# Kernel tuning notes

Hardware: AMD Instinct MI355X
Metric: run time of the kernel (lower is better)

Reference implementation:

```python
import math
import numpy as np
import jax
import jax.numpy as jnp
from jax import lax

D_MODEL = 1024
BATCH = 2
SEQ = 16384
DEPTH = 2

GRID_W = 64
CTX_LEN = 256
N_MIXERS = 4
GROUP_WIDTH = D_MODEL // N_MIXERS
MIX_WIDTH = N_MIXERS * GROUP_WIDTH
HEAD_DIM = 64
D_FF = 4 * D_MODEL
EPS = 1e-6
NEG_INF = -1e30
ROPE_BASE = 10000.0

DA_HEADS = GROUP_WIDTH // HEAD_DIM
DA_QK_DIM = HEAD_DIM // 2
DA_V_DIM = HEAD_DIM
DA_Q_BLOCK = 128
HG_HEADS = 4
HG_DK = GROUP_WIDTH // HG_HEADS
HG_DV = GROUP_WIDTH // HG_HEADS
HG_CHUNK = 64
NA_HEADS = GROUP_WIDTH // HEAD_DIM
NA_KH = 8
NA_KW = 16
NA_Q_BLOCK_W = 16
NA_BAND_W = 2 * NA_KW
SW_HEADS = GROUP_WIDTH // HEAD_DIM
SW_KV_HEADS = 2
SW_GROUPS = SW_HEADS // SW_KV_HEADS
SW_WINDOW = 128
SW_BLOCK = 128

IN_SIZES = (GROUP_WIDTH, GROUP_WIDTH, GROUP_WIDTH,
            GROUP_WIDTH, GROUP_WIDTH, GROUP_WIDTH, GROUP_WIDTH, GROUP_WIDTH,
            GROUP_WIDTH, GROUP_WIDTH, GROUP_WIDTH,
            SW_HEADS * HEAD_DIM, SW_KV_HEADS * HEAD_DIM, SW_KV_HEADS * HEAD_DIM)
IN_COLS = sum(IN_SIZES)


def rmsnorm(x, g):
    xf = x.astype(jnp.float32)
    y = xf * lax.rsqrt(jnp.mean(xf * xf, axis=-1, keepdims=True) + EPS)
    return (y * g.astype(jnp.float32)).astype(x.dtype)


def split_heads(x, n_heads, head_dim):
    b, s, _ = x.shape
    return x.reshape(b, s, n_heads, head_dim).transpose(0, 2, 1, 3)


def merge_heads(x):
    b, n, s, d = x.shape
    return x.transpose(0, 2, 1, 3).reshape(b, s, n * d)


def split_cols(p):
    idx = np.cumsum(IN_SIZES)[:-1].tolist()
    return jnp.split(p, idx, axis=-1)


def axial_rope_tables(n_tokens, rot_dim, dtype):
    t = jnp.arange(n_tokens, dtype=jnp.int32)
    row = (t // GRID_W).astype(jnp.float32)
    col = (t % GRID_W).astype(jnp.float32)
    axis_dim = rot_dim // 2
    inv_freq = ROPE_BASE ** (-jnp.arange(0, axis_dim, 2, dtype=jnp.float32) / axis_dim)
    ang_r = row[:, None] * inv_freq
    ang_c = col[:, None] * inv_freq
    return tuple(a.astype(dtype) for a in (jnp.cos(ang_r), jnp.sin(ang_r), jnp.cos(ang_c), jnp.sin(ang_c)))


def rotate(x, cos, sin):
    x1, x2 = jnp.split(x, 2, axis=-1)
    return jnp.concatenate([x1 * cos - x2 * sin, x1 * sin + x2 * cos], axis=-1)


def apply_axial_rope(x, tables):
    cos_r, sin_r, cos_c, sin_c = tables
    x_row, x_col = jnp.split(x, 2, axis=-1)
    return jnp.concatenate([rotate(x_row, cos_r, sin_r), rotate(x_col, cos_c, sin_c)], axis=-1)


def adaln_params(cond, w_mod, b_mod):
    return jnp.split(jax.nn.silu(cond) @ w_mod + b_mod, 6, axis=-1)


def modulate(x, g, shift, scale):
    return rmsnorm(x, g) * (1.0 + scale) + shift


def squared_relu_mlp(h, w1, w2):
    return jnp.square(jax.nn.relu(h @ w1)) @ w2


def diff_attention(lat, ctx, q_gain, k_gain, lam_vecs, sub_gain, lam_init, rope_tabs, need_ctx):
    q_l, k_l, v_l = lat
    q_c, k_c, v_c = ctx

    def qk(x, gain, rope):
        b, s, _ = x.shape
        x = rmsnorm(split_heads(x, 2 * DA_HEADS, DA_QK_DIM), gain)
        if rope:
            x = apply_axial_rope(x, rope_tabs)
        return x.reshape(b, DA_HEADS, 2, s, DA_QK_DIM)

    ql, kl = qk(q_l, q_gain, True), qk(k_l, k_gain, True)
    kc = qk(k_c, k_gain, False)
    vl, vc = split_heads(v_l, DA_HEADS, DA_V_DIM), split_heads(v_c, DA_HEADS, DA_V_DIM)
    k_all = jnp.concatenate([kc, kl], axis=3)
    v_all = jnp.concatenate([vc, vl], axis=2)
    lv = lam_vecs.astype(jnp.float32)
    lam = jnp.exp(jnp.sum(lv[0] * lv[1])) - jnp.exp(jnp.sum(lv[2] * lv[3])) + lam_init
    scale = DA_QK_DIM ** -0.5

    def attend(q, k, v):
        s = jnp.einsum('bhmqd,bhmkd->bhmqk', q, k).astype(jnp.float32) * scale
        a = jax.nn.softmax(s, axis=-1)
        a = a[:, :, 0] - lam * a[:, :, 1]
        return jnp.einsum('bhqk,bhkd->bhqd', a.astype(v.dtype), v)

    def finish(o):
        return merge_heads(rmsnorm(o, sub_gain) * (1.0 - lam_init))

    b, _, _, s, _ = ql.shape
    nb = s // DA_Q_BLOCK
    qb = ql.reshape(b, DA_HEADS, 2, nb, DA_Q_BLOCK, DA_QK_DIM).transpose(3, 0, 1, 2, 4, 5)
    o = lax.map(lambda q_blk: attend(q_blk, k_all, v_all), qb)
    o = o.transpose(1, 2, 0, 3, 4).reshape(b, DA_HEADS, s, DA_V_DIM)
    out_c = finish(attend(qk(q_c, q_gain, False), kc, vc)) if need_ctx else None
    return finish(o), out_c


def hgrn2_chunk_scan(q, k, v, log_f, state0, need_out):
    b, h, t, _ = q.shape
    dv = v.shape[-1]
    n = t // HG_CHUNK

    def chunks(a):
        return a.astype(jnp.float32).reshape(b, h, n, HG_CHUNK, a.shape[-1]).transpose(2, 0, 1, 3, 4)

    lower = jnp.tril(jnp.ones((HG_CHUNK, HG_CHUNK), dtype=bool))[:, :, None]

    def step(state, inp):
        qc, kc, vc, gc = inp
        cum = jnp.cumsum(gc, axis=2)
        last = cum[:, :, -1]
        new_state = jnp.exp(last)[..., None] * state + jnp.einsum(
            'bhsk,bhsv->bhkv', kc * jnp.exp(last[:, :, None] - cum), vc)
        if not need_out:
            return new_state, None
        o_inter = jnp.einsum('bhtk,bhkv->bhtv', qc * jnp.exp(cum), state)
        rel = jnp.where(lower, cum[:, :, :, None, :] - cum[:, :, None, :, :], -jnp.inf)
        scores = jnp.einsum('bhtk,bhsk,bhtsk->bhts', qc, kc, jnp.exp(rel))
        o_intra = jnp.einsum('bhts,bhsv->bhtv', scores, vc)
        return new_state, o_inter + o_intra

    state, out = lax.scan(step, state0.astype(jnp.float32),
                          (chunks(q), chunks(k), chunks(v), chunks(log_f)))
    if need_out:
        out = out.transpose(1, 2, 0, 3, 4).reshape(b, h, t, dv).astype(v.dtype)
    return out, state


def hgrn2_mixer(lat, ctx, lower_bound, out_gain, need_ctx):
    def prep(parts):
        q, i, g, f_fw, f_bw = parts
        dirs = []
        for f, lb in ((f_fw, lower_bound[0]), (f_bw, lower_bound[1])):
            f = lb + (1.0 - lb) * jax.nn.sigmoid(f.astype(jnp.float32))
            dirs.append((split_heads(jnp.log(f), HG_HEADS, HG_DK), split_heads(1.0 - f, HG_HEADS, HG_DK)))
        return split_heads(q, HG_HEADS, HG_DK), split_heads(i, HG_HEADS, HG_DV), g, dirs

    ql, vl, gl, dirs_l = prep(lat)
    qc, vc, gc, dirs_c = prep(ctx)
    b = ql.shape[0]
    zero_state = jnp.zeros((b, HG_HEADS, HG_DK, HG_DV), jnp.float32)
    out_l, out_c = 0.0, 0.0
    for d, flip in enumerate((False, True)):
        rev = (lambda a: jnp.flip(a, axis=2)) if flip else (lambda a: a)
        logf_c, k_c = dirs_c[d]
        logf_l, k_l = dirs_l[d]
        o_c, s_c = hgrn2_chunk_scan(rev(qc), rev(k_c), rev(vc), rev(logf_c), zero_state, need_ctx)
        o_l, _ = hgrn2_chunk_scan(rev(ql), rev(k_l), rev(vl), rev(logf_l), s_c, True)
        out_l = out_l + rev(o_l)
        if need_ctx:
            out_c = out_c + rev(o_c)

    def finish(o, g):
        return merge_heads(rmsnorm(o, out_gain)) * jax.nn.silu(g)

    return finish(out_l, gl), (finish(out_c, gc) if need_ctx else None)


def neighbourhood_attention(lat, ctx, q_gain, k_gain, rpb, need_ctx):
    q_l, k_l, v_l = lat
    q_c, k_c, v_c = ctx
    ql = rmsnorm(split_heads(q_l, NA_HEADS, HEAD_DIM), q_gain)
    kl = rmsnorm(split_heads(k_l, NA_HEADS, HEAD_DIM), k_gain)
    vl = split_heads(v_l, NA_HEADS, HEAD_DIM)
    kc = rmsnorm(split_heads(k_c, NA_HEADS, HEAD_DIM), k_gain)
    vc = split_heads(v_c, NA_HEADS, HEAD_DIM)
    b, h, s, d = ql.shape
    rows = s // GRID_W
    kh = min(NA_KH, rows)
    ncb = GRID_W // NA_Q_BLOCK_W
    scale = d ** -0.5
    q_cols = (jnp.arange(ncb) * NA_Q_BLOCK_W)[:, None] + jnp.arange(NA_Q_BLOCK_W)
    win_start = jnp.clip(q_cols - NA_KW // 2, 0, GRID_W - NA_KW)
    band_start = jnp.clip(jnp.arange(ncb) * NA_Q_BLOCK_W - NA_KW // 2, 0, GRID_W - NA_BAND_W)
    key_cols = band_start[:, None] + jnp.arange(NA_BAND_W)
    kcol = key_cols[:, None, :]
    col_valid = (kcol >= win_start[..., None]) & (kcol < win_start[..., None] + NA_KW)
    dj = jnp.clip(kcol - q_cols[..., None], -(NA_KW - 1), NA_KW - 1) + (NA_KW - 1)
    rpb_cols = rpb.astype(jnp.float32)[:, :, dj]
    row_start = jnp.clip(jnp.arange(rows) - NA_KH // 2, 0, rows - kh)
    kl_g = kl.reshape(b, h, rows, GRID_W, d)
    vl_g = vl.reshape(b, h, rows, GRID_W, d)
    q_rows = ql.reshape(b, h, rows, ncb, NA_Q_BLOCK_W, d).transpose(2, 0, 1, 3, 4, 5)
    n_lat = kh * NA_BAND_W

    def one_row(args):
        r, rs, q = args
        k_band = lax.dynamic_slice_in_dim(kl_g, rs, kh, axis=2)[:, :, :, key_cols]
        v_band = lax.dynamic_slice_in_dim(vl_g, rs, kh, axis=2)[:, :, :, key_cols]
        s_lat = jnp.einsum('bhcqd,bhrckd->bhcqrk', q, k_band).astype(jnp.float32) * scale
        di = rs + jnp.arange(kh) - r + (NA_KH - 1)
        bias = rpb_cols[:, di].transpose(0, 2, 3, 1, 4)
        s_lat = jnp.where(col_valid[:, :, None, :], s_lat + bias, NEG_INF)
        s_ctx = jnp.einsum('bhcqd,bhkd->bhcqk', q, kc).astype(jnp.float32) * scale
        a = jax.nn.softmax(jnp.concatenate(
            [s_lat.reshape(b, h, ncb, NA_Q_BLOCK_W, n_lat), s_ctx], axis=-1), axis=-1).astype(q.dtype)
        a_lat = a[..., :n_lat].reshape(b, h, ncb, NA_Q_BLOCK_W, kh, NA_BAND_W)
        return (jnp.einsum('bhcqrk,bhrckd->bhcqd', a_lat, v_band)
                + jnp.einsum('bhcqk,bhkd->bhcqd', a[..., n_lat:], vc))

    o = lax.map(one_row, (jnp.arange(rows), row_start, q_rows))
    o = o.transpose(1, 2, 0, 3, 4, 5).reshape(b, h, s, d)
    out_c = None
    if need_ctx:
        qc = rmsnorm(split_heads(q_c, NA_HEADS, HEAD_DIM), q_gain)
        sc = jnp.einsum('bhqd,bhkd->bhqk', qc, kc).astype(jnp.float32) * scale
        out_c = merge_heads(jnp.einsum('bhqk,bhkd->bhqd', jax.nn.softmax(sc, axis=-1).astype(vc.dtype), vc))
    return merge_heads(o), out_c


def softmax_with_sink(scores, sink_b):
    sink_col = jnp.broadcast_to(sink_b, scores.shape[:-1] + (1,))
# ... rest of the reference not shown
```

## Files before the change

### kernel.hip

```cpp
#include <hip/hip_runtime.h>
#include <hip/hip_cooperative_groups.h>
#include <cstdio>
#include <cstdint>
namespace cg = cooperative_groups;

#ifndef MULTI_LAUNCH
#define MULTI_LAUNCH 0
#endif

#define DI __device__ __forceinline__
typedef unsigned short bf16_t;
typedef short bf16x8 __attribute__((ext_vector_type(8)));
typedef float f32x16 __attribute__((ext_vector_type(16)));
typedef float f32x4 __attribute__((ext_vector_type(4)));
typedef float f32x2 __attribute__((ext_vector_type(2)));
typedef unsigned u32x4 __attribute__((ext_vector_type(4)));
typedef unsigned u32x2 __attribute__((ext_vector_type(2)));
typedef __bf16 bf16x2_t __attribute__((ext_vector_type(2)));

constexpr int SEQ = 16384, CTX = 256, DM = 1024, TL = 32768, TC = 512, TA = 33280, NP = 3328, DFF = 4096, UA = 16640;
constexpr int NCHUNK = 260;
constexpr float EPS = 1e-6f, LOG2E = 1.4426950408889634f;
constexpr int SMEM_BYTES = 73728;
constexpr int LDS_STRIDE = 144;

#define MFMA32(a, b, c) __builtin_amdgcn_mfma_f32_32x32x16_bf16((a), (b), (c), 0, 0, 0)

DI unsigned pk2(float a, float b) { f32x2 v = {a, b}; return __builtin_bit_cast(unsigned, __builtin_convertvector(v, bf16x2_t)); }
DI float bf_lo(unsigned u) { return __uint_as_float(u << 16); }
DI float bf_hi(unsigned u) { return __uint_as_float(u & 0xffff0000u); }
DI bf16_t tobf(float a) { return (bf16_t)(pk2(a, 0.f) & 0xffffu); }
DI float fexp2(float x) { return __builtin_amdgcn_exp2f(x); }
DI void sum16_nopk(float& acc, const float (&pe)[16]) {
  asm volatile("s_nop 0\n\tv_add_f32 %0, %1, %0\n\tv_add_f32 %0, %2, %0\n\tv_add_f32 %0, %3, %0\n\tv_add_f32 %0, %4, %0\n\t"
               "v_add_f32 %0, %5, %0\n\tv_add_f32 %0, %6, %0\n\tv_add_f32 %0, %7, %0\n\tv_add_f32 %0, %8, %0\n\t"
               "v_add_f32 %0, %9, %0\n\tv_add_f32 %0, %10, %0\n\tv_add_f32 %0, %11, %0\n\tv_add_f32 %0, %12, %0\n\t"
               "v_add_f32 %0, %13, %0\n\tv_add_f32 %0, %14, %0\n\tv_add_f32 %0, %15, %0\n\tv_add_f32 %0, %16, %0"
               : "+v"(acc)
               : "v"(pe[0]), "v"(pe[1]), "v"(pe[2]), "v"(pe[3]), "v"(pe[4]), "v"(pe[5]), "v"(pe[6]), "v"(pe[7]),
                 "v"(pe[8]), "v"(pe[9]), "v"(pe[10]), "v"(pe[11]), "v"(pe[12]), "v"(pe[13]), "v"(pe[14]), "v"(pe[15]));
}
DI float wave_sum(float v) {
#pragma unroll
  for (int o = 32; o > 0; o >>= 1) v += __shfl_xor(v, o);
  return v;
}
DI float wave_max(float v) {
#pragma unroll
  for (int o = 32; o > 0; o >>= 1) v = fmaxf(v, __shfl_xor(v, o));
  return v;
}
DI int ltid() { int t = threadIdx.x & 255; asm volatile("" : "+v"(t)); return t; }
DI int ltid512() { int t = threadIdx.x; asm volatile("" : "+v"(t)); return t; }
DI unsigned xcc_id() { return (unsigned)__builtin_amdgcn_s_getreg((3 << 11) | 20) & 0xFu; }
DI int rowOfU(int b, int u) { return u < CTX ? TL + b * CTX + u : b * SEQ + (u - CTX); }

struct Params {
  const float *x, *c, *ctx, *c_ctx, *w_mod, *b_mod, *norm1_g, *norm2_g, *w_in, *w_out;
  const float *da_q_gain, *da_k_gain, *da_lambda, *da_sub_gain, *hg_lb_logits, *hg_out_gain;
  const float *na_q_gain, *na_k_gain, *na_rpb, *sw_q_gain, *sw_k_gain, *sw_sink, *w_ff1, *w_ff2;
  float* out;
  float* Xc;
  float* mod;
  float* Hdec;
  float* lbtab;
  bf16_t* WinT;
  bf16_t* WoutT;
  bf16_t* W1T;
  bf16_t* W2T;
  bf16_t* H;
  float* HL;
  bf16_t* P;
  bf16_t* MO;
  bf16_t* VtA;
  bf16_t* VtC;
  bf16_t* VtD;
  unsigned* xcnt;
};

DI void phase0(const Params& p, unsigned char* smem, int bid, int nb) {
  const int tid = ltid();
  constexpr int n_mod = 2 * 96;
  constexpr int t_in = 16 * 52, t_out = 16 * 16, t_f1 = 16 * 64, t_f2 = 64 * 16;
  constexpr int per_layer = t_in + t_out + t_f1 + t_f2;
  constexpr int total = n_mod + 2 * per_layer;
  float* fs = (float*)smem;
  if (bid == 0) {
    for (int i = tid; i < 512; i += 256) {
      const float l0 = p.hg_lb_logits[i], l1 = p.hg_lb_logits[512 + i];
      p.lbtab[i] = 0.f;
      p.lbtab[512 + i] = 1.f / (1.f + expf(l0 - l1));
    }
  }
  for (int it = bid; it < total; it += nb) {
    if (it < n_mod) {
      const int l = it / 96, col0 = (it % 96) * 64;
      float* sc = fs;
      float* red = fs + 3072;
      for (int i = tid; i < 3072; i += 256) {
        const int cond = i >> 10, k = i & 1023;
        const float v = cond == 0 ? p.c[k] : (cond == 1 ? p.c[1024 + k] : p.c_ctx[k]);
        sc[i] = v / (1.f + expf(-v));
      }
      __syncthreads();
      const int kg = tid >> 6, j = tid & 63;
      float a0 = 0.f, a1 = 0.f, a2 = 0.f;
      const float* wp = p.w_mod + ((size_t)l * 1024 + kg * 256) * 6144 + col0 + j;
#pragma unroll 8
      for (int k = 0; k < 256; ++k) {
        const float w = wp[(size_t)k * 6144];
        a0 += sc[kg * 256 + k] * w; a1 += sc[1024 + kg * 256 + k] * w; a2 += sc[2048 + kg * 256 + k] * w;
      }
      red[(kg * 3 + 0) * 64 + j] = a0; red[(kg * 3 + 1) * 64 + j] = a1; red[(kg * 3 + 2) * 64 + j] = a2;
      __syncthreads();
      if (tid < 192) {
        const int cond = tid >> 6, jj = tid & 63;
        float s = p.b_mod[l * 6144 + col0 + jj];
#pragma unroll
        for (int g = 0; g < 4; ++g) s += red[(g * 3 + cond) * 64 + jj];
        p.mod[(l * 3 + cond) * 6144 + col0 + jj] = s;
      }
    } else {
      int idx = it - n_mod;
      const int l = idx / per_layer; idx -= l * per_layer;
      const float* src; bf16_t* dst; int K, N;
      if (idx < t_in) { src = p.w_in + (size_t)l * 1024 * NP; dst = p.WinT + (size_t)l * NP * 1024; K = 1024; N = NP; }
      else if (idx < t_in + t_out) { idx -= t_in; src = p.w_out + (size_t)l * 1024 * 1024; dst = p.WoutT + (size_t)l * 1024 * 1024; K = 1024; N = 1024; }
      else if (idx < t_in + t_out + t_f1) { idx -= t_in + t_out; src = p.w_ff1 + (size_t)l * 1024 * DFF; dst = p.W1T + (size_t)l * DFF * 1024; K = 1024; N = DFF; }
      else { idx -= t_in + t_out + t_f1; src = p.w_ff2 + (size_t)l * DFF * 1024; dst = p.W2T + (size_t)l * 1024 * DFF; K = DFF; N = 1024; }
      const int ntn = N >> 6, kt = idx / ntn, nt = idx % ntn, k0 = kt * 64, n0 = nt * 64;
// ... 136 lines not shown
    G_STORE(ra0, rb0, 0);
    __syncthreads();
#pragma unroll 1
    for (int kt = 0; kt < nk; kt += 2) {
      const int k2 = kt + 2 < nk ? kt + 2 : 0, k3 = kt + 3 < nk ? kt + 3 : 1;
      G_LOAD(ra0, rb0, k2);
      G_COMPUTE(0);
      G_STORE(ra1, rb1, 1);
      __syncthreads();
      G_LOAD(ra1, rb1, k3);
      G_COMPUTE(1);
      G_STORE(ra0, rb0, 0);
      __syncthreads();
    }
#pragma unroll
    for (int ni = 0; ni < 2; ++ni)
#pragma unroll
      for (int mi = 0; mi < 2; ++mi) {
        const int m = pm * 128 + wm * 64 + mi * 32 + l31;
#pragma unroll
        for (int g = 0; g < 4; ++g) {
          const int n = pn * 128 + wn * 64 + ni * 32 + 8 * g + 4 * hh;
          f32x4 v = {acc[ni][mi][4 * g], acc[ni][mi][4 * g + 1], acc[ni][mi][4 * g + 2], acc[ni][mi][4 * g + 3]};
          epi(m, n, v);
        }
      }
  }
}

struct EpiResidAtomic {
  static constexpr bool kBf16 = false;
  float* dl; float* dc; const float* gate; int row0;
  DI void operator()(int m, int n, f32x4 v) const {
    const int row = m + row0;
    float* d = row < TL ? dl + (size_t)row * DM : dc + (size_t)(row - TL) * DM;
    const int mi = row < TL ? (row >> 14) : 2;
    const f32x4 g = *(const f32x4*)(gate + mi * 6144 + n);
#pragma unroll
    for (int j = 0; j < 4; ++j) unsafeAtomicAdd(d + n + j, g[j] * v[j]);
  }
};

template <class Epi>
DI void gemm_phase512(const bf16_t* A, const bf16_t* Bt, int mtiles, int ntiles, int K, int Kper, int ksplit, const Epi& epi,
                      unsigned char* smem, int bid, int nb) {
  const int tid = ltid512(), lane = tid & 63, wave = tid >> 6;
  const int wm = wave & 1, wn = wave >> 1, l31 = lane & 31, hh = lane >> 5;
  constexpr int OPB = 256 * LDS_STRIDE;
  unsigned char* As0 = smem;
  unsigned char* Bs0 = smem + 2 * OPB;
  const int nk = Kper >> 6;
  const int ldrow = tid >> 3, ldcol = (tid & 7) * 8;
  const int ntile = mtiles * ntiles, total = ntile * ksplit;
  for (int it = bid; it < total; it += nb) {
    const int tile = it / ksplit, ks = it - tile * ksplit;
    const int band = tile / (8 * ntiles), rr = tile - band * 8 * ntiles;
    const int rib = (mtiles - 8 * band) < 8 ? (mtiles - 8 * band) : 8;
    const int pn = rr / rib, pm = 8 * band + rr % rib;
    const bf16_t* Ap = A + (size_t)(pm * 256 + ldrow) * K + ks * Kper + ldcol;
    const bf16_t* Bp = Bt + (size_t)(pn * 256 + ldrow) * K + ks * Kper + ldcol;
    f32x16 acc[2][4];
#pragma unroll
    for (int a = 0; a < 2; ++a)
#pragma unroll
      for (int b = 0; b < 4; ++b)
#pragma unroll
        for (int i = 0; i < 16; ++i) acc[a][b][i] = 0.f;
    u32x4 ra[4], rb[4];
#define H_LOAD(KT) do { _Pragma("unroll") for (int i = 0; i < 4; ++i) { ra[i] = *(const u32x4*)(Ap + (size_t)i * 64 * K + (KT) * 64); rb[i] = *(const u32x4*)(Bp + (size_t)i * 64 * K + (KT) * 64); } } while (0)
#define H_STORE(BUF) do { unsigned char* Aw = As0 + (BUF) * OPB; unsigned char* Bw = Bs0 + (BUF) * OPB; \
      _Pragma("unroll") for (int i = 0; i < 4; ++i) { *(u32x4*)(Aw + (ldrow + 64 * i) * LDS_STRIDE + ldcol * 2) = ra[i]; *(u32x4*)(Bw + (ldrow + 64 * i) * LDS_STRIDE + ldcol * 2) = rb[i]; } } while (0)
    H_LOAD(0);
    H_STORE(0);
    H_LOAD(1);
    __syncthreads();
#pragma unroll 1
    for (int kt = 0; kt < nk; ++kt) {
      const int buf = kt & 1;
      const int kn = kt + 2 < nk ? kt + 2 : 0;
      const unsigned char* As = As0 + buf * OPB;
      const unsigned char* Bs = Bs0 + buf * OPB;
      unsigned char* Aw = As0 + (buf ^ 1) * OPB;
      unsigned char* Bw = Bs0 + (buf ^ 1) * OPB;
#pragma unroll
      for (int k16 = 0; k16 < 4; ++k16) {
        bf16x8 wf[2], af[4];
#pragma unroll
        for (int i = 0; i < 2; ++i) wf[i] = *(const bf16x8*)(Bs + (wn * 64 + i * 32 + l31) * LDS_STRIDE + (k16 * 16 + 8 * hh) * 2);
#pragma unroll
        for (int i = 0; i < 4; ++i) af[i] = *(const bf16x8*)(As + (wm * 128 + i * 32 + l31) * LDS_STRIDE + (k16 * 16 + 8 * hh) * 2);
#pragma unroll
        for (int ni = 0; ni < 2; ++ni)
#pragma unroll
          for (int mi = 0; mi < 4; ++mi) acc[ni][mi] = MFMA32(wf[ni], af[mi], acc[ni][mi]);
        *(u32x4*)(Aw + (ldrow + 64 * k16) * LDS_STRIDE + ldcol * 2) = ra[k16];
        *(u32x4*)(Bw + (ldrow + 64 * k16) * LDS_STRIDE + ldcol * 2) = rb[k16];
        ra[k16] = *(const u32x4*)(Ap + (size_t)k16 * 64 * K + kn * 64);
        rb[k16] = *(const u32x4*)(Bp + (size_t)k16 * 64 * K + kn * 64);
        __builtin_amdgcn_sched_barrier(0);
      }
      __syncthreads();
    }
    {
      unsigned char* wl = smem + wave * 18432;
      const int m0 = pm * 256 + wm * 128, n0 = pn * 256 + wn * 64;
      if constexpr (Epi::kBf16) {
#pragma unroll
        for (int ni = 0; ni < 2; ++ni)
#pragma unroll
          for (int mi = 0; mi < 4; ++mi)
#pragma unroll
            for (int g = 0; g < 4; ++g) {
              u32x2 w;
              w[0] = pk2(Epi::act(acc[ni][mi][4 * g]), Epi::act(acc[ni][mi][4 * g + 1]));
              w[1] = pk2(Epi::act(acc[ni][mi][4 * g + 2]), Epi::act(acc[ni][mi][4 * g + 3]));
              *(u32x2*)(wl + (mi * 32 + l31) * LDS_STRIDE + (ni * 32 + 8 * g + 4 * hh) * 2) = w;
            }
        asm volatile("" ::: "memory");
#pragma unroll
        for (int i = 0; i < 16; ++i) {
          const int row = (lane >> 3) + 8 * i, ch = lane & 7;
          const u32x4 w = *(const u32x4*)(wl + row * LDS_STRIDE + ch * 16);
          *(u32x4*)(epi.O + (size_t)(m0 + row) * epi.ldc + n0 + ch * 8) = w;
        }
      } else {
#pragma unroll
        for (int half = 0; half < 2; ++half) {
          if (half) asm volatile("" ::: "memory");
#pragma unroll
          for (int ni = 0; ni < 2; ++ni)
#pragma unroll
            for (int mh = 0; mh < 2; ++mh)
#pragma unroll
              for (int g = 0; g < 4; ++g) {
                const int mi = 2 * half + mh;
                f32x4 v = {acc[ni][mi][4 * g], acc[ni][mi][4 * g + 1], acc[ni][mi][4 * g + 2], acc[ni][mi][4 * g + 3]};
                *(f32x4*)(wl + (mh * 32 + l31) * 272 + (ni * 32 + 8 * g + 4 * hh) * 4) = v;
              }
          asm volatile("" ::: "memory");
#pragma unroll
          for (int i = 0; i < 16; ++i) {
            const int row = (lane >> 4) + 4 * i, ch = lane & 15;
            const f32x4 v = *(const f32x4*)(wl + row * 272 + ch * 16);
            epi(m0 + half * 64 + row, n0 + ch * 4, v);
          }
        }
      }
    }
    __syncthreads();
  }
}

DI float hg_lb(const Params& p, int layer, int d, int j) { return p.lbtab[(layer * 2 + d) * 256 + j]; }

DI void prep32_item(const Params& p, int layer, int it) {
  const int idx = it * 256 + ltid();
  const int row = idx >> 4, j = idx & 15, isk = j >> 3, sub = j & 7;
  bf16_t* ptr = p.P + (size_t)row * NP + isk * 256 + sub * 32;
  const float* gain = (isk ? p.da_k_gain : p.da_q_gain) + layer * 32;
  float v[32];
#pragma unroll
  for (int i = 0; i < 4; ++i) {
    const u32x4 w = *(const u32x4*)(ptr + 8 * i);
#pragma unroll
    for (int q = 0; q < 4; ++q) { v[8 * i + 2 * q] = bf_lo(w[q]); v[8 * i + 2 * q + 1] = bf_hi(w[q]); }
  }
  float ss = 0.f;
#pragma unroll
  for (int i = 0; i < 32; ++i) ss += v[i] * v[i];
  const float r = rsqrtf(ss * (1.f / 32.f) + EPS);
#pragma unroll
  for (int i = 0; i < 32; ++i) v[i] = v[i] * r * gain[i];
  if (row < TL) {
    const int t = row & (SEQ - 1);
    const float gr = (float)(t >> 6), gc = (float)(t & 63);
#pragma unroll
    for (int i = 0; i < 8; ++i) {
      constexpr float FRA[8] = {1.f, 0.31622776601683794f, 0.1f, 0.031622776601683794f, 0.01f, 0.0031622776601683794f, 0.001f, 0.00031622776601683794f};
      const float fr = FRA[i];
      const float ar = gr * fr, ac = gc * fr;
      const float cr = __cosf(ar), sr = __sinf(ar), cc = __cosf(ac), sc = __sinf(ac);
      const float x1 = v[i], x2 = v[8 + i];
      v[i] = x1 * cr - x2 * sr; v[8 + i] = x1 * sr + x2 * cr;
      const float y1 = v[16 + i], y2 = v[24 + i];
      v[16 + i] = y1 * cc - y2 * sc; v[24 + i] = y1 * sc + y2 * cc;
    }
  }
  const float qs = isk ? 1.f : (0.17677669529663687f * LOG2E);
#pragma unroll
  for (int i = 0; i < 4; ++i) {
    u32x4 w;
#pragma unroll
    for (int q = 0; q < 4; ++q) w[q] = pk2(v[8 * i + 2 * q] * qs, v[8 * i + 2 * q + 1] * qs);
    *(u32x4*)(ptr + 8 * i) = w;
  }
}

DI void prep64_item(const Params& p, int layer, int it) {
  const int idx = it * 256 + ltid();
  const int row = idx / 14, j = idx % 14;
  int col; const float* gain; bool rope, isq;
  if (j < 4) { col = 2048 + 64 * j; gain = p.na_q_gain; rope = false; isq = true; }
// ... 74 lines not shown
}

DI int hg_row(int b, int d, int n, int pp) {
  if (n < 4) { const int c = d ? 255 - (64 * n + pp) : 64 * n + pp; return TL + b * CTX + c; }
  const int t = d ? SEQ - 1 - (64 * (n - 4) + pp) : 64 * (n - 4) + pp;
  return b * SEQ + t;
}

#define MFMA16(a, b, c) __builtin_amdgcn_mfma_f32_16x16x32_bf16((a), (b), (c), 0, 0, 0)
DI bf16x8 pack8(const f32x4& a, const f32x4& b) {
  u32x4 w; w[0] = pk2(a[0], a[1]); w[1] = pk2(a[2], a[3]); w[2] = pk2(b[0], b[1]); w[3] = pk2(b[2], b[3]);
  return __builtin_bit_cast(bf16x8, w);
}

DI void prefix64(float* cumT, float* psum, int tid, float (&c)[16]) {
  const int k = tid & 63, qd = tid >> 6;
  float* row = cumT + k * 68 + 16 * qd;
#pragma unroll
  for (int i4 = 0; i4 < 4; ++i4) { const f32x4 t = *(const f32x4*)(row + 4 * i4); c[4 * i4] = t[0]; c[4 * i4 + 1] = t[1]; c[4 * i4 + 2] = t[2]; c[4 * i4 + 3] = t[3]; }
#pragma unroll
  for (int i = 1; i < 16; ++i) c[i] += c[i - 1];
  psum[qd * 64 + k] = c[15];
  __syncthreads();
  float off = 0.f;
#pragma unroll
  for (int q = 0; q < 3; ++q) off += (q < qd) ? psum[q * 64 + k] : 0.f;
#pragma unroll
  for (int i = 0; i < 16; ++i) c[i] += off;
#pragma unroll
  for (int i4 = 0; i4 < 4; ++i4) { f32x4 t = {c[4 * i4], c[4 * i4 + 1], c[4 * i4 + 2], c[4 * i4 + 3]}; *(f32x4*)(row + 4 * i4) = t; }
}

DI void hgsum_item(const Params& p, int layer, int it, unsigned char* smem) {
  const int tid = ltid();
  const int n = it % NCHUNK, chain = it / NCHUNK, d = chain & 1, hh = (chain >> 1) & 3, b = chain >> 3;
  float* cumT = (float*)smem;
  float* wT = cumT + 64 * 68;
  float* vT = wT + 64 * 68;
  float* psum = vT + 64 * 68;
  const int pp = tid >> 2, kq = (tid & 3) * 16;
  {
    const int row = hg_row(b, d, n, pp);
    const bf16_t* pr = p.P + (size_t)row * NP;
    const bf16_t* fp = pr + 1536 + d * 256 + hh * 64 + kq;
    const bf16_t* vp = pr + 1024 + hh * 64 + kq;
    const u32x4 f0 = *(const u32x4*)fp, f1 = *(const u32x4*)(fp + 8), v0 = *(const u32x4*)vp, v1 = *(const u32x4*)(vp + 8);
    float fx[16], vx[16];
#pragma unroll
    for (int q = 0; q < 4; ++q) { fx[2 * q] = bf_lo(f0[q]); fx[2 * q + 1] = bf_hi(f0[q]); fx[8 + 2 * q] = bf_lo(f1[q]); fx[8 + 2 * q + 1] = bf_hi(f1[q]);
                                  vx[2 * q] = bf_lo(v0[q]); vx[2 * q + 1] = bf_hi(v0[q]); vx[8 + 2 * q] = bf_lo(v1[q]); vx[8 + 2 * q + 1] = bf_hi(v1[q]); }
#pragma unroll
    for (int j = 0; j < 16; ++j) {
      const float lb = hg_lb(p, layer, d, hh * 64 + kq + j);
      const float sg = 1.f / (1.f + expf(-fx[j]));
      const float f = lb + (1.f - lb) * sg;
      cumT[(kq + j) * 68 + pp] = logf(f) * LOG2E;
      wT[(kq + j) * 68 + pp] = 1.f - f;
      vT[(kq + j) * 68 + pp] = vx[j];
    }
  }
  __syncthreads();
  { float c[16]; prefix64(cumT, psum, tid, c); }
  __syncthreads();
#pragma unroll
  for (int j = 0; j < 16; ++j) {
    const int k = kq + j;
    wT[k * 68 + pp] *= fexp2(cumT[k * 68 + 63] - cumT[k * 68 + pp]);
  }
  __syncthreads();
  {
    const int wv = tid >> 6, lane = tid & 63, lc = lane & 15, lq = lane >> 4;
    f32x4 acc[4];
#pragma unroll
    for (int vt = 0; vt < 4; ++vt) acc[vt] = (f32x4){0.f, 0.f, 0.f, 0.f};
#pragma unroll
    for (int ks = 0; ks < 2; ++ks) {
      const float* ar = wT + (16 * wv + lc) * 68 + 32 * ks + 8 * lq;
      const bf16x8 af = pack8(*(const f32x4*)ar, *(const f32x4*)(ar + 4));
#pragma unroll
      for (int vt = 0; vt < 4; ++vt) {
        const float* br = vT + (16 * vt + lc) * 68 + 32 * ks + 8 * lq;
        const bf16x8 bf = pack8(*(const f32x4*)br, *(const f32x4*)(br + 4));
        acc[vt] = MFMA16(af, bf, acc[vt]);
      }
    }
    float* L = p.HL + ((size_t)(chain * NCHUNK + n)) * 4096;
#pragma unroll
    for (int vt = 0; vt < 4; ++vt)
#pragma unroll
      for (int i = 0; i < 4; ++i) L[(16 * wv + 4 * lq + i) * 64 + 16 * vt + lc] = acc[vt][i];
    if (tid < 64) p.Hdec[(chain * NCHUNK + n) * 64 + tid] = fexp2(cumT[tid * 68 + 63]);
  }
  __syncthreads();
}

DI void prep_phase(const Params& p, int layer, unsigned char* smem, int bid, int nb) {
  constexpr int n_hg = 16 * NCHUNK;
  constexpr int n_vt = 2 * NCHUNK * 10;
  constexpr int n_p32 = TA * 16 / 256;
  constexpr int n_p64 = TA * 14 / 256;
  constexpr int total = n_hg + n_vt + n_p32 + n_p64;
  for (int it = bid; it < total; it += nb) {
    if (it < n_hg) hgsum_item(p, layer, it, smem);
    else if (it < n_hg + n_vt) vt_item(p, it - n_hg, smem);
    else if (it < n_hg + n_vt + n_p32) prep32_item(p, layer, it - n_hg - n_vt);
    else prep64_item(p, layer, it - n_hg - n_vt - n_p32);
  }
}

// ... 253 lines not shown
      *(u32x2*)(op + dv) = w;
    }
}

DI void mix_phase(const Params& p, int layer, unsigned char* smem, unsigned char* smem_all, int bid, int nb, int rrank) {
  const int wave = ltid() >> 6;
  const int n_scan = 256, n_lat = 1024, n_ctx = layer == 0 ? 16 : 0;
  const int e0 = n_scan, e1 = e0 + n_lat, e2 = e1 + n_ctx, e3 = e2 + n_lat, e4 = e3 + n_lat, e5 = e4 + n_ctx, e6 = e5 + n_ctx;
  {
    const int rnb_ = nb >> 1, per_r = (rnb_ >> 3) > 0 ? (rnb_ >> 3) : 1;
    const int bh = rrank / per_r, jj = rrank - bh * per_r;
    if (bh < 8)
      for (int qb = jj; qb < 64; qb += per_r) attnA_block(p, layer, smem_all, bh >> 2, bh & 3, (bh >> 2) * SEQ + qb * 256, 0, UA);
    if (layer == 0)
      for (int j = rrank; j < 8; j += rnb_) attnA_block(p, layer, smem_all, j >> 2, j & 3, TL + (j >> 2) * CTX, 0, CTX);
    __syncthreads();
  }
  float* rpb_lds = (float*)smem;
  for (int i = ltid(); i < 4 * 465; i += 256) rpb_lds[i] = p.na_rpb[layer * 4 * 465 + i] * LOG2E;
  __syncthreads();
  for (int it = 2 * rrank + (bid & 1); it < e6; it += nb) {
    if (it < e0) scan_item(p, it);
    else if (it < e1) {
    } else if (it < e2) {
    } else if (it < e3) {
      const int j = it - e2, qb = j & 127, hq = (j >> 7) & 3, b = j >> 9;
      const int t0 = qb * 128 + wave * 32;
      attn64_wave<1>(p, layer, b, hq, b * SEQ + t0, t0, rpb_lds, smem + 8192 + wave * W64_BYTES);
    } else if (it < e4) {
      const int j = it - e3, qb = j & 127, hq = (j >> 7) & 3, b = j >> 9;
      const int t0 = qb * 128 + wave * 32;
      attn64_wave<0>(p, layer, b, hq, b * SEQ + t0, t0, rpb_lds, smem + 8192 + wave * W64_BYTES);
    } else if (it < e5) {
      const int j = it - e4, qb = j & 1, hq = (j >> 1) & 3, b = j >> 3;
      attn64_wave<3>(p, layer, b, hq, TL + b * CTX + qb * 128 + wave * 32, 0, rpb_lds, smem + 8192 + wave * W64_BYTES);
    } else {
      const int j = it - e5, qb = j & 1, hq = (j >> 1) & 3, b = j >> 3;
      attn64_wave<2>(p, layer, b, hq, TL + b * CTX + qb * 128 + wave * 32, 0, rpb_lds, smem + 8192 + wave * W64_BYTES);
    }
  }
}


template <int D>
DI void hgrn_dir(const Params& p, int layer, unsigned char* smem, int b, int hh, int n, f32x4 (&acc)[4]) {
  const int tid = ltid();
  const int chain = (b * 4 + hh) * 2 + D;
  float* cumT = (float*)smem;
  float* qT = cumT + 64 * 68;
  float* kT = qT + 64 * 68;
  float* vT = kT + 64 * 68;
  float* psum = vT + 64 * 68;
  float kreg[16], qreg[16];
  {
    const int pp = tid >> 2, kq = (tid & 3) * 16;
    const int row = hg_row(b, D, n, pp);
    const bf16_t* pr = p.P + (size_t)row * NP;
    const bf16_t* qp = pr + 768 + hh * 64 + kq;
    const bf16_t* fp = pr + 1536 + D * 256 + hh * 64 + kq;
    const bf16_t* vp = pr + 1024 + hh * 64 + kq;
    const u32x4 q0 = *(const u32x4*)qp, q1 = *(const u32x4*)(qp + 8), f0 = *(const u32x4*)fp, f1 = *(const u32x4*)(fp + 8),
                v0 = *(const u32x4*)vp, v1 = *(const u32x4*)(vp + 8);
    const float* Sg = p.HL + ((size_t)(chain * NCHUNK + n)) * 4096 + tid * 16;
    f32x4 s4[4];
#pragma unroll
    for (int i = 0; i < 4; ++i) s4[i] = *(const f32x4*)(Sg + 4 * i);
    float qx[16], fx[16], vx[16];
#pragma unroll
    for (int q = 0; q < 4; ++q) {
      qx[2 * q] = bf_lo(q0[q]); qx[2 * q + 1] = bf_hi(q0[q]); qx[8 + 2 * q] = bf_lo(q1[q]); qx[8 + 2 * q + 1] = bf_hi(q1[q]);
      fx[2 * q] = bf_lo(f0[q]); fx[2 * q + 1] = bf_hi(f0[q]); fx[8 + 2 * q] = bf_lo(f1[q]); fx[8 + 2 * q + 1] = bf_hi(f1[q]);
      vx[2 * q] = bf_lo(v0[q]); vx[2 * q + 1] = bf_hi(v0[q]); vx[8 + 2 * q] = bf_lo(v1[q]); vx[8 + 2 * q + 1] = bf_hi(v1[q]);
    }
#pragma unroll
    for (int j = 0; j < 16; ++j) {
      const float lb = hg_lb(p, layer, D, hh * 64 + kq + j);
      const float sg = 1.f / (1.f + expf(-fx[j]));
      const float f = lb + (1.f - lb) * sg;
      cumT[(kq + j) * 68 + pp] = logf(f) * LOG2E;
      qT[(kq + j) * 68 + pp] = qx[j];
      qreg[j] = qx[j];
      kreg[j] = 1.f - f;
      vT[(kq + j) * 68 + pp] = vx[j];
      kT[(kq + j) * 68 + pp] = s4[j >> 2][j & 3];
    }
  }
  __syncthreads();
  {
    float c[16];
    prefix64(cumT, psum, tid, c);
    float* qrow = qT + (tid & 63) * 68 + 16 * (tid >> 6);
#pragma unroll
    for (int i4 = 0; i4 < 4; ++i4) {
      f32x4 t = *(const f32x4*)(qrow + 4 * i4);
#pragma unroll
      for (int a = 0; a < 4; ++a) t[a] *= fexp2(c[4 * i4 + a]);
      *(f32x4*)(qrow + 4 * i4) = t;
    }
  }
  __syncthreads();
  const int wv = tid >> 6, lane = tid & 63, lc = lane & 15, lq = lane >> 4;
  const int ppos = D ? 16 * (3 - wv) + 15 - lc : 16 * wv + lc;
  {
#pragma unroll
    for (int ks = 0; ks < 2; ++ks) {
      f32x4 b0, b1;
#pragma unroll
      for (int j = 0; j < 4; ++j) { b0[j] = qT[(32 * ks + 8 * lq + j) * 68 + ppos]; b1[j] = qT[(32 * ks + 8 * lq + 4 + j) * 68 + ppos]; }
      const bf16x8 bf = pack8(b0, b1);
#pragma unroll
      for (int vt = 0; vt < 4; ++vt) {
        const float* ar = kT + (16 * vt + lc) * 68 + 32 * ks + 8 * lq;
        const bf16x8 af = pack8(*(const f32x4*)ar, *(const f32x4*)(ar + 4));
        acc[vt] = MFMA16(af, bf, acc[vt]);
      }
    }
  }
  __syncthreads();
  {
    const int pp = tid >> 2, kq = (tid & 3) * 16;
#pragma unroll
    for (int j = 0; j < 16; ++j) { kT[(kq + j) * 68 + pp] = kreg[j]; qT[(kq + j) * 68 + pp] = qreg[j]; }
  }
  __syncthreads();
  {
    const int I = wv;
    bf16x8 af[2];
    float rf[2][8];
#pragma unroll
    for (int ks = 0; ks < 2; ++ks) {
      f32x4 a0, a1;
#pragma unroll
      for (int j = 0; j < 8; ++j) {
        const int k = 32 * ks + 8 * lq + j;
        rf[ks][j] = cumT[k * 68 + 16 * I];
        const float e = qT[k * 68 + 16 * I + lc] * fexp2(cumT[k * 68 + 16 * I + lc] - rf[ks][j]);
        if (j < 4) a0[j] = e; else a1[j - 4] = e;
      }
// ... 29 lines not shown
  __syncthreads();
  {
#pragma unroll
    for (int ks = 0; ks < 2; ++ks) {
      const float* br = kT + ppos * 68 + 32 * ks + 8 * lq;
      const bf16x8 bf = pack8(*(const f32x4*)br, *(const f32x4*)(br + 4));
#pragma unroll
      for (int vt = 0; vt < 4; ++vt) {
        const float* ar = vT + (16 * vt + lc) * 68 + 32 * ks + 8 * lq;
        const bf16x8 af = pack8(*(const f32x4*)ar, *(const f32x4*)(ar + 4));
        acc[vt] = MFMA16(af, bf, acc[vt]);
      }
    }
  }
  __syncthreads();
}

DI void hgout_phase(const Params& p, int layer, unsigned char* smem, int bid, int nb) {
  const int tid = ltid();
  const int n_lat = 2 * 4 * 256, n_ctx = layer == 0 ? 2 * 4 * 4 : 0;
  for (int it = bid; it < n_lat + n_ctx; it += nb) {
    int b, hh, n0, n1, rowbase;
    if (it < n_lat) { const int m = it & 255; hh = (it >> 8) & 3; b = it >> 10; n0 = 4 + m; n1 = 4 + 255 - m; rowbase = b * SEQ + 64 * m; }
    else { const int j = it - n_lat, mc = j & 3; hh = (j >> 2) & 3; b = j >> 4; n0 = mc; n1 = 3 - mc; rowbase = TL + b * CTX + 64 * mc; }
    f32x4 acc[4];
#pragma unroll
    for (int vt = 0; vt < 4; ++vt) acc[vt] = (f32x4){0.f, 0.f, 0.f, 0.f};
    hgrn_dir<0>(p, layer, smem, b, hh, n0, acc);
    hgrn_dir<1>(p, layer, smem, b, hh, n1, acc);
    const int wv = tid >> 6, lane = tid & 63, lc = lane & 15, lq = lane >> 4;
    const int row = rowbase + 16 * wv + lc;
    float ss = 0.f;
#pragma unroll
    for (int vt = 0; vt < 4; ++vt)
#pragma unroll
      for (int i = 0; i < 4; ++i) ss += acc[vt][i] * acc[vt][i];
    ss += __shfl_xor(ss, 16); ss += __shfl_xor(ss, 32);
    const float r = rsqrtf(ss * (1.f / 64.f) + EPS);
#pragma unroll
    for (int vt = 0; vt < 4; ++vt) {
      const int v0 = 16 * vt + 4 * lq;
      const f32x4 og = *(const f32x4*)(p.hg_out_gain + layer * 64 + v0);
      const u32x2 gw = *(const u32x2*)(p.P + (size_t)row * NP + 1280 + hh * 64 + v0);
      const float gx[4] = {bf_lo(gw[0]), bf_hi(gw[0]), bf_lo(gw[1]), bf_hi(gw[1])};
      float y[4];
#pragma unroll
      for (int i = 0; i < 4; ++i) y[i] = acc[vt][i] * r * og[i] * (gx[i] / (1.f + expf(-gx[i])));
      u32x2 w; w[0] = pk2(y[0], y[1]); w[1] = pk2(y[2], y[3]);
      *(u32x2*)(p.MO + (size_t)row * DM + 256 + hh * 64 + v0) = w;
    }
  }
}

#if MULTI_LAUNCH
#define SYNC_OR_RETURN(ph) do { if (phase_sel == (ph)) return; } while (0)
#define RUN(ph) (phase_sel == (ph))
#else
#define RUN(ph) (true)
#endif

__global__ void __launch_bounds__(512) fwd_kernel(Params p, int phase_sel) {
  __shared__ __attribute__((aligned(16))) unsigned char smem_all[2 * SMEM_BYTES];
  const int rbid = blockIdx.x, rnb = gridDim.x;
  const int vb = __builtin_amdgcn_readfirstlane((int)(threadIdx.x >> 8));
  const int bid = rbid * 2 + vb, nb = rnb * 2;
  unsigned char* smem = smem_all + vb * SMEM_BYTES;
#if !MULTI_LAUNCH
  cg::grid_group grid = cg::this_grid();
#define GSYNC() grid.sync()
#else
#define GSYNC() do {} while (0)
#endif
  __shared__ int s_rank[2];
  if (threadIdx.x == 0) { const unsigned x = xcc_id(); s_rank[0] = (int)x; s_rank[1] = (int)atomicAdd(&p.xcnt[x], 1u); }
  int ph = 0;
  if (RUN(ph)) phase0(p, smem, bid, nb);
  GSYNC(); ++ph;
  if (threadIdx.x == 0) {
    int r = s_rank[1];
    for (int y = 0; y < s_rank[0]; ++y) r += (int)__hip_atomic_load(&p.xcnt[y], __ATOMIC_RELAXED, __HIP_MEMORY_SCOPE_AGENT);
    s_rank[0] = r;
  }
  __syncthreads();
  const int rrank = __builtin_amdgcn_readfirstlane(s_rank[0]);
  for (int layer = 0; layer < 2; ++layer) {
    const float* modl = p.mod + layer * 3 * 6144;
    const float* rl = layer == 0 ? p.x : p.out;
    const float* rc = layer == 0 ? p.ctx : p.Xc;
    if (RUN(ph)) norm_phase(rl, rc, TA, p.norm1_g + layer * DM, modl, 0, 1024, p.H, bid, nb);
    GSYNC(); ++ph;
    if (RUN(ph)) { EpiBf16 e{p.P, NP}; gemm_phase512(p.H, p.WinT + (size_t)layer * NP * 1024, TA / 256, NP / 256, 1024, 1024, 1, e, smem_all, rrank, rnb); }
    GSYNC(); ++ph;
    if (RUN(ph)) prep_phase(p, layer, smem, bid, nb);
    GSYNC(); ++ph;
    if (RUN(ph)) mix_phase(p, layer, smem, smem_all, bid, nb, rrank);
    GSYNC(); ++ph;
    if (RUN(ph)) hgout_phase(p, layer, smem, bid, nb);
    GSYNC(); ++ph;
    const int mrows = layer == 0 ? TA : TL;
    if (RUN(ph)) { EpiResid e{rl, rc, p.out, p.Xc, modl + 2048, 0}; gemm_phase512(p.MO, p.WoutT + (size_t)layer * 1024 * 1024, mrows / 256, 4, 1024, 1024, 1, e, smem_all, rrank, rnb); }
    GSYNC(); ++ph;
    if (RUN(ph)) norm_phase(p.out, p.Xc, mrows, p.norm2_g + layer * DM, modl, 3072, 4096, p.H, bid, nb);
    GSYNC(); ++ph;
    const int nchunks = layer == 0 ? 3 : 2;
    for (int ch = 0; ch < nchunks; ++ch) {
      const int row0 = ch * 16384, rows = ch < 2 ? 16384 : TC;
      if (RUN(ph)) { EpiRelu2 e{p.P, DFF}; gemm_phase512(p.H + (size_t)row0 * DM, p.W1T + (size_t)layer * DFF * 1024, rows / 256, DFF / 256, 1024, 1024, 1, e, smem_all, rrank, rnb); }
      GSYNC(); ++ph;
      if (RUN(ph)) {
        if (ch < 2) { EpiResid e{p.out, p.Xc, p.out, p.Xc, modl + 5 * 1024, row0}; gemm_phase512(p.P, p.W2T + (size_t)layer * 1024 * DFF, rows / 256, 4, DFF, DFF, 1, e, smem_all, rrank, rnb); }
        else { EpiResidAtomic e{p.out, p.Xc, modl + 5 * 1024, row0}; gemm_phase512(p.P, p.W2T + (size_t)layer * 1024 * DFF, rows / 256, 4, DFF, 256, 16, e, smem_all, rrank, rnb); }
      }
      GSYNC(); ++ph;
    }
  }
}

static size_t align_up(size_t v) { return (v + 255) & ~(size_t)255; }

extern "C" void kernel_launch(void* const* d_in, const int* in_sizes, int n_in, void* d_out, int out_size, void* d_ws, size_t ws_size,
                              hipStream_t stream) {
  Params p{};
  const float** f = (const float**)&p;
  for (int i = 0; i < 24; ++i) f[i] = (const float*)d_in[i];
  p.out = (float*)d_out;
  unsigned char* w = (unsigned char*)d_ws; size_t off = 0;
  auto take = [&](size_t bytes) { void* r = w + off; off = align_up(off + bytes); return r; };
  p.Xc = (float*)take((size_t)TC * DM * 4);
  p.mod = (float*)take((size_t)2 * 3 * 6144 * 4);
  p.Hdec = (float*)take((size_t)16 * NCHUNK * 64 * 4);
  p.lbtab = (float*)take((size_t)2 * 2 * 256 * 4);
  p.WinT = (bf16_t*)take((size_t)2 * NP * 1024 * 2);
  p.WoutT = (bf16_t*)take((size_t)2 * 1024 * 1024 * 2);
  p.W1T = (bf16_t*)take((size_t)2 * DFF * 1024 * 2);
  p.W2T = (bf16_t*)take((size_t)2 * DFF * 1024 * 2);
  p.H = (bf16_t*)take((size_t)TA * DM * 2);
  p.HL = (float*)p.H;
  p.P = (bf16_t*)take((size_t)TA * NP * 2);
  p.MO = (bf16_t*)take((size_t)TA * DM * 2);
  p.VtA = (bf16_t*)take((size_t)2 * 4 * 64 * UA * 2);
  p.VtC = (bf16_t*)take((size_t)2 * 4 * 64 * UA * 2);
  p.VtD = (bf16_t*)take((size_t)2 * 2 * 64 * UA * 2);
  p.xcnt = (unsigned*)take(256);
  if (off > ws_size) { fprintf(stderr, "workspace too small: need %zu have %zu\n", off, ws_size); return; }
#if MULTI_LAUNCH
  const int nphase = 1 + 7 + 6 + 7 + 4;
  for (int ph = 0; ph < nphase; ++ph) hipLaunchKernelGGL(fwd_kernel, dim3(256), dim3(512), 0, stream, p, ph);
#else
  static int grid_blocks = 0;
  int phase_sel = -1;
  void* args[] = {&p, &phase_sel};
  if (!grid_blocks) {
    int dev = 0, cus = 0, per_cu = 0;
    (void)hipGetDevice(&dev);
    (void)hipDeviceGetAttribute(&cus, hipDeviceAttributeMultiprocessorCount, dev);
    (void)hipOccupancyMaxActiveBlocksPerMultiprocessor(&per_cu, fwd_kernel, 512, 0);
    if (per_cu < 1) per_cu = 1;
    grid_blocks = cus;
  }
  (void)hipMemsetAsync(p.xcnt, 0, 256, stream);
  hipError_t e = hipLaunchCooperativeKernel((void*)fwd_kernel, dim3(grid_blocks), dim3(512), args, 0, stream);
  if (e != hipSuccess) fprintf(stderr, "cooperative launch failed: %s (grid %d)\n", hipGetErrorString(e), grid_blocks);
#endif
}
```

Measured before the change: 5.749 ms.

## Add hierarchical XCD grid barrier, prefetch next GEMM tile, use fast transcendentals

Replaces cooperative-groups grid.sync with a two-level barrier that counts blocks per XCD and then across XCDs, to cut the cost of the many grid-wide phase syncs. The persistent GEMM loop now prefetches the next tile's first K-slice into registers before running the epilogue, overlapping global loads with the store phase. The HGRN sigmoid and log switch to hardware rcp/exp2/log intrinsics. The state load is changed to coalesced reads followed by a transposed LDS write. The custom barrier adds spin-timeout logic and relies on workspace layout for the memset that zeroes it.

Result: faster. 5.222 ms (-9.2%).

```diff
diff --git a/kernel.hip b/kernel.hip
--- a/kernel.hip
+++ b/kernel.hip
@@ -76,6 +76,7 @@
   bf16_t* VtC;
   bf16_t* VtD;
   unsigned* xcnt;
+  unsigned* xbar;
 };
 
 DI void phase0(const Params& p, unsigned char* smem, int bid, int nb) {
@@ -318,25 +319,28 @@
   const int nk = Kper >> 6;
   const int ldrow = tid >> 3, ldcol = (tid & 7) * 8;
   const int ntile = mtiles * ntiles, total = ntile * ksplit;
-  for (int it = bid; it < total; it += nb) {
-    const int tile = it / ksplit, ks = it - tile * ksplit;
-    const int band = tile / (8 * ntiles), rr = tile - band * 8 * ntiles;
-    const int rib = (mtiles - 8 * band) < 8 ? (mtiles - 8 * band) : 8;
-    const int pn = rr / rib, pm = 8 * band + rr % rib;
-    const bf16_t* Ap = A + (size_t)(pm * 256 + ldrow) * K + ks * Kper + ldcol;
-    const bf16_t* Bp = Bt + (size_t)(pn * 256 + ldrow) * K + ks * Kper + ldcol;
-    f32x16 acc[2][4];
-#pragma unroll
-    for (int a = 0; a < 2; ++a)
-#pragma unroll
-      for (int b = 0; b < 4; ++b)
-#pragma unroll
-        for (int i = 0; i < 16; ++i) acc[a][b][i] = 0.f;
-    u32x4 ra[4], rb[4];
+#define H_TILE(IT, PM, PN, AP, BP) do { const int tile_ = (IT) / ksplit, ks_ = (IT) - tile_ * ksplit; \
+    const int band_ = tile_ / (8 * ntiles), rr_ = tile_ - band_ * 8 * ntiles; \
+    const int rib_ = (mtiles - 8 * band_) < 8 ? (mtiles - 8 * band_) : 8; \
+    PN = rr_ / rib_; PM = 8 * band_ + rr_ % rib_; \
+    AP = A + (size_t)(PM * 256 + ldrow) * K + ks_ * Kper + ldcol; BP = Bt + (size_t)(PN * 256 + ldrow) * K + ks_ * Kper + ldcol; } while (0)
 #define H_LOAD(KT) do { _Pragma("unroll") for (int i = 0; i < 4; ++i) { ra[i] = *(const u32x4*)(Ap + (size_t)i * 64 * K + (KT) * 64); rb[i] = *(const u32x4*)(Bp + (size_t)i * 64 * K + (KT) * 64); } } while (0)
 #define H_STORE(BUF) do { unsigned char* Aw = As0 + (BUF) * OPB; unsigned char* Bw = Bs0 + (BUF) * OPB; \
       _Pragma("unroll") for (int i = 0; i < 4; ++i) { *(u32x4*)(Aw + (ldrow + 64 * i) * LDS_STRIDE + ldcol * 2) = ra[i]; *(u32x4*)(Bw + (ldrow + 64 * i) * LDS_STRIDE + ldcol * 2) = rb[i]; } } while (0)
-    H_LOAD(0);
+  int it = bid;
+  if (it >= total) return;
+  int pm, pn; const bf16_t* Ap; const bf16_t* Bp;
+  H_TILE(it, pm, pn, Ap, Bp);
+  u32x4 ra[4], rb[4];
+  H_LOAD(0);
+  for (;;) {
+    f32x16 acc[2][4];
+#pragma unroll
+    for (int a = 0; a < 2; ++a)
+#pragma unroll
+      for (int b = 0; b < 4; ++b)
+#pragma unroll
+        for (int i = 0; i < 16; ++i) acc[a][b][i] = 0.f;
     H_STORE(0);
     H_LOAD(1);
     __syncthreads();
@@ -367,9 +371,16 @@
       }
       __syncthreads();
     }
+    const int itn = it + nb;
+    const bool more = itn < total;
+    int pmn = pm, pnn = pn; const bf16_t* Apn = Ap; const bf16_t* Bpn = Bp;
+    if (more) H_TILE(itn, pmn, pnn, Apn, Bpn);
+    const int pm_cur = pm, pn_cur = pn;
+    Ap = Apn; Bp = Bpn;
+    H_LOAD(0);
     {
       unsigned char* wl = smem + wave * 18432;
-      const int m0 = pm * 256 + wm * 128, n0 = pn * 256 + wn * 64;
+      const int m0 = pm_cur * 256 + wm * 128, n0 = pn_cur * 256 + wn * 64;
       if constexpr (Epi::kBf16) {
 #pragma unroll
         for (int ni = 0; ni < 2; ++ni)
@@ -414,6 +425,8 @@
       }
     }
     __syncthreads();
+    if (!more) break;
+    it = itn; pm = pmn; pn = pnn;
   }
 }
 
@@ -594,9 +607,9 @@
 #pragma unroll
     for (int j = 0; j < 16; ++j) {
       const float lb = hg_lb(p, layer, d, hh * 64 + kq + j);
-      const float sg = 1.f / (1.f + expf(-fx[j]));
+      const float sg = __builtin_amdgcn_rcpf(1.f + fexp2(-fx[j] * LOG2E));
       const float f = lb + (1.f - lb) * sg;
-      cumT[(kq + j) * 68 + pp] = logf(f) * LOG2E;
+      cumT[(kq + j) * 68 + pp] = __builtin_amdgcn_logf(f);
       wT[(kq + j) * 68 + pp] = 1.f - f;
       vT[(kq + j) * 68 + pp] = vx[j];
     }
@@ -956,6 +969,7 @@
   float* vT = kT + 64 * 68;
   float* psum = vT + 64 * 68;
   float kreg[16], qreg[16];
+  f32x4 s4s[4];
   {
     const int pp = tid >> 2, kq = (tid & 3) * 16;
     const int row = hg_row(b, D, n, pp);
@@ -965,10 +979,12 @@
     const bf16_t* vp = pr + 1024 + hh * 64 + kq;
     const u32x4 q0 = *(const u32x4*)qp, q1 = *(const u32x4*)(qp + 8), f0 = *(const u32x4*)fp, f1 = *(const u32x4*)(fp + 8),
                 v0 = *(const u32x4*)vp, v1 = *(const u32x4*)(vp + 8);
-    const float* Sg = p.HL + ((size_t)(chain * NCHUNK + n)) * 4096 + tid * 16;
+    const float* Sg = p.HL + ((size_t)(chain * NCHUNK + n)) * 4096;
     f32x4 s4[4];
 #pragma unroll
-    for (int i = 0; i < 4; ++i) s4[i] = *(const f32x4*)(Sg + 4 * i);
+    for (int i = 0; i < 4; ++i) s4[i] = *(const f32x4*)(Sg + (tid + 256 * i) * 4);
+#pragma unroll
+    for (int i = 0; i < 4; ++i) s4s[i] = s4[i];
     float qx[16], fx[16], vx[16];
 #pragma unroll
     for (int q = 0; q < 4; ++q) {
@@ -979,15 +995,20 @@
 #pragma unroll
     for (int j = 0; j < 16; ++j) {
       const float lb = hg_lb(p, layer, D, hh * 64 + kq + j);
-      const float sg = 1.f / (1.f + expf(-fx[j]));
+      const float sg = __builtin_amdgcn_rcpf(1.f + fexp2(-fx[j] * LOG2E));
       const float f = lb + (1.f - lb) * sg;
-      cumT[(kq + j) * 68 + pp] = logf(f) * LOG2E;
+      cumT[(kq + j) * 68 + pp] = __builtin_amdgcn_logf(f);
       qT[(kq + j) * 68 + pp] = qx[j];
       qreg[j] = qx[j];
       kreg[j] = 1.f - f;
       vT[(kq + j) * 68 + pp] = vx[j];
-      kT[(kq + j) * 68 + pp] = s4[j >> 2][j & 3];
-    }
+    }
+  }
+#pragma unroll
+  for (int i = 0; i < 4; ++i) {
+    const int k = (tid + 256 * i) >> 4, v = (tid & 15) * 4;
+#pragma unroll
+    for (int c = 0; c < 4; ++c) kT[(v + c) * 68 + k] = s4s[i][c];
   }
   __syncthreads();
   {
@@ -1123,6 +1144,76 @@
   }
 }
 
+#define XB_TMO      128
+#define XB_XCNT(j)  (256  + 64 * (j))
+#define XB_XSUB(j)  (1280 + 64 * (j))
+#define XB_XGEN(j)  (2304 + 64 * (j))
+#define XB_TOP      3328
+#define XB_TOPGEN   3392
+#define XCD_BAR_WORDS 3456
+#define XB_SPIN_CAP (1u << 18)
+#define LAS __attribute__((address_space(3)))
+
+__device__ __forceinline__ unsigned xb_ld(unsigned* p)              { return __hip_atomic_load(p, __ATOMIC_RELAXED, __HIP_MEMORY_SCOPE_AGENT); }
+__device__ __forceinline__ unsigned xb_add(unsigned* p, unsigned v) { return __hip_atomic_fetch_add(p, v, __ATOMIC_RELAXED, __HIP_MEMORY_SCOPE_AGENT); }
+__device__ __forceinline__ unsigned xb_xcc_id() { return (unsigned)__builtin_amdgcn_s_getreg((3 << 11) | 20) & 0xFu; }
+#define XB_SPIN(cond, bar) do { unsigned _sp = 0; while (cond) { __builtin_amdgcn_s_sleep(1); \
+    if ((++_sp & 255u) == 0u) { if (xb_ld(&(bar)[XB_TMO])) break; if (_sp > XB_SPIN_CAP) { atomicAdd(&(bar)[XB_TMO], 1u); break; } } } } while (0)
+
+struct XcdBarrier {
+    unsigned* bar; unsigned x;
+    volatile LAS unsigned* st;
+};
+
+__device__ __forceinline__ XcdBarrier xcd_barrier_post(unsigned* bar, volatile LAS unsigned* st) {
+    XcdBarrier b; b.bar = bar; b.x = xb_xcc_id(); b.st = st;
+    if (threadIdx.x == 0) (void)xb_add(&bar[XB_XCNT(b.x)], 1u);
+    return b;
+}
+__device__ __forceinline__ void xcd_barrier_complete(unsigned* bar, unsigned x, unsigned& nloc, unsigned& nx) {
+    const unsigned G = gridDim.x * gridDim.y * gridDim.z;
+    unsigned sum, cnt, mine, sp = 0u;
+    for (;;) {
+        sum = 0u; cnt = 0u; mine = 0u;
+#pragma unroll
+        for (unsigned j = 0; j < 16; ++j) { const unsigned c = xb_ld(&bar[XB_XCNT(j)]); sum += c; cnt += (c > 0u) ? 1u : 0u; mine = (j == x) ? c : mine; }
+        if (sum == G) break;
+        __builtin_amdgcn_s_sleep(1);
+        if ((++sp & 255u) == 0u) { if (xb_ld(&bar[XB_TMO])) break; if (sp > XB_SPIN_CAP) { atomicAdd(&bar[XB_TMO], 1u); break; } }
+    }
+    nloc = mine > 0u ? mine : 1u; nx = cnt > 0u ? cnt : 1u;
+}
+
+__device__ __forceinline__ void xcd_barrier(const XcdBarrier& b) {
+    asm volatile("s_waitcnt vmcnt(0)" ::: "memory");
+    __syncthreads();
+    if (threadIdx.x == 0) {
+        unsigned* bar = b.bar;
+        __builtin_amdgcn_s_waitcnt(0);
+        unsigned nloc = b.st[0], nx = b.st[1];
+        if (nloc == 0u) { xcd_barrier_complete(bar, b.x, nloc, nx); b.st[0] = nloc; b.st[1] = nx; }
+        const unsigned old = xb_add(&bar[XB_XSUB(b.x)], 1u);
+        const unsigned gen = old / nloc;
+        if (old + 1u == (gen + 1u) * nloc) {
+            __builtin_amdgcn_fence(__ATOMIC_RELEASE, "agent");
+            asm volatile("s_waitcnt vmcnt(0)" ::: "memory");
+            const unsigned og = xb_add(&bar[XB_TOP], 1u);
+            const unsigned tg = og / nx;
+            if (og + 1u == (tg + 1u) * nx) xb_add(&bar[XB_TOPGEN], 1u);
+            else XB_SPIN(xb_ld(&bar[XB_TOPGEN]) == tg, bar);
+            __builtin_amdgcn_fence(__ATOMIC_ACQUIRE, "agent");
+            xb_add(&bar[XB_XGEN(b.x)], 1u);
+            asm volatile("s_waitcnt vmcnt(0)" ::: "memory");
+        } else {
+            XB_SPIN(xb_ld(&bar[XB_XGEN(b.x)]) == gen, bar);
+            __builtin_amdgcn_fence(__ATOMIC_ACQUIRE, "agent");
+            asm volatile("s_waitcnt vmcnt(0)" ::: "memory");
+        }
+    }
+    __syncthreads();
+}
+
+
 #if MULTI_LAUNCH
 #define SYNC_OR_RETURN(ph) do { if (phase_sel == (ph)) return; } while (0)
 #define RUN(ph) (phase_sel == (ph))
@@ -1136,17 +1227,17 @@
   const int vb = __builtin_amdgcn_readfirstlane((int)(threadIdx.x >> 8));
   const int bid = rbid * 2 + vb, nb = rnb * 2;
   unsigned char* smem = smem_all + vb * SMEM_BYTES;
-#if !MULTI_LAUNCH
   cg::grid_group grid = cg::this_grid();
-#define GSYNC() grid.sync()
-#else
-#define GSYNC() do {} while (0)
-#endif
+  __shared__ __attribute__((aligned(16))) unsigned xb_words[4];
+  if (threadIdx.x < 4) xb_words[threadIdx.x] = 0u;
+  __syncthreads();
+  const XcdBarrier xb = xcd_barrier_post(p.xbar, (volatile LAS unsigned*)xb_words);
+#define GSYNC() xcd_barrier(xb)
   __shared__ int s_rank[2];
   if (threadIdx.x == 0) { const unsigned x = xcc_id(); s_rank[0] = (int)x; s_rank[1] = (int)atomicAdd(&p.xcnt[x], 1u); }
   int ph = 0;
   if (RUN(ph)) phase0(p, smem, bid, nb);
-  GSYNC(); ++ph;
+  grid.sync(); ++ph;
   if (threadIdx.x == 0) {
     int r = s_rank[1];
     for (int y = 0; y < s_rank[0]; ++y) r += (int)__hip_atomic_load(&p.xcnt[y], __ATOMIC_RELAXED, __HIP_MEMORY_SCOPE_AGENT);
@@ -1213,6 +1304,7 @@
   p.VtC = (bf16_t*)take((size_t)2 * 4 * 64 * UA * 2);
   p.VtD = (bf16_t*)take((size_t)2 * 2 * 64 * UA * 2);
   p.xcnt = (unsigned*)take(256);
+  p.xbar = (unsigned*)take((size_t)XCD_BAR_WORDS * 4);
   if (off > ws_size) { fprintf(stderr, "workspace too small: need %zu have %zu\n", off, ws_size); return; }
 #if MULTI_LAUNCH
   const int nphase = 1 + 7 + 6 + 7 + 4;
@@ -1229,7 +1321,7 @@
     if (per_cu < 1) per_cu = 1;
     grid_blocks = cus;
   }
-  (void)hipMemsetAsync(p.xcnt, 0, 256, stream);
+  (void)hipMemsetAsync(p.xcnt, 0, 256 + (size_t)XCD_BAR_WORDS * 4, stream);
   hipError_t e = hipLaunchCooperativeKernel((void*)fwd_kernel, dim3(grid_blocks), dim3(512), args, 0, stream);
   if (e != hipSuccess) fprintf(stderr, "cooperative launch failed: %s (grid %d)\n", hipGetErrorString(e), grid_blocks);
 #endif
```
